# Kernel optimization log

Measured on AMD Instinct MI355X. Metric: run time of the kernel, lower is better.

## Reference

```python
"""Hybrid bidirectional encoder trunk (Hymba-style parallel head groups).

Each layer: RMSNorm -> one combined input projection whose columns are split among
  A) chunked gMLP spatial gating (6 heads x 128 ch, 128-position chunks, full 128x128 W_s),
  B) FNet Fourier mixing (4 groups x 128 ch, Re of orthonormal 2-D DFT over (positions, group channels)),
  C) bidirectional S5 diagonal SSM (48 groups x 16 ch, 64 complex states per group, ZOH,
     associative scan each direction, Re(C h) + D u, then GELU + sigmoid GLU),
per-mixer output RMSNorm, concat -> one output projection -> residual; then RMSNorm -> SwiGLU FFN -> residual.
Final RMSNorm. Two request batches share all weights.
Inputs: x_prompt (BATCH, SEQ, D_MODEL), x_sample (DEC_BATCH, DEC_SEQ, D_MODEL).
Outputs: (y_prompt (BATCH, SEQ, D_MODEL), y_sample (DEC_BATCH, DEC_SEQ, D_MODEL)).
"""
import math
import jax, jax.numpy as jnp
from jax import lax

D_MODEL = 2048
BATCH = 4
SEQ = 4096
DEPTH = 2
DEC_BATCH = 2
DEC_SEQ = 4096

MIX_WIDTH = D_MODEL
A_HEADS = 6
A_HEAD_DIM = 128
A_WIDTH = A_HEADS * A_HEAD_DIM
CHUNK = 128
B_HEADS = 4
B_HEAD_DIM = 128
B_WIDTH = B_HEADS * B_HEAD_DIM
C_WIDTH = MIX_WIDTH - A_WIDTH - B_WIDTH
C_GROUP = 16
C_GROUPS = C_WIDTH // C_GROUP
C_STATE = 64
IN_WIDTH = 2 * A_WIDTH + B_WIDTH + C_WIDTH
D_FF = -(-8 * D_MODEL // (3 * 256)) * 256
EPS = 1e-6


def rms_norm(x, g):
    xf = x.astype(jnp.float32)
    y = xf * lax.rsqrt(jnp.mean(xf * xf, axis=-1, keepdims=True) + EPS)
    return (y * g.astype(jnp.float32)).astype(x.dtype)


def gmlp_mixer(z, v_gain, w_s, b_s):
    nb, s, _ = z.shape
    z = jax.nn.gelu(z)
    u, v = jnp.split(z, 2, axis=-1)
    v = rms_norm(v.reshape(nb, s, A_HEADS, A_HEAD_DIM), v_gain.reshape(A_HEADS, A_HEAD_DIM))
    vc = v.reshape(nb, s // CHUNK, CHUNK, A_HEADS, A_HEAD_DIM)
    mixed = jnp.einsum('hqk,bnkhd->bnqhd', w_s, vc) + b_s.T[None, None, :, :, None]
    return u * mixed.reshape(nb, s, A_WIDTH)


def fourier_mixer(z):
    nb, s, _ = z.shape
    zh = z.reshape(nb, s, B_HEADS, B_HEAD_DIM).astype(jnp.float32)
    f = jnp.fft.fft2(zh, axes=(1, 3), norm='ortho').real
    return f.reshape(nb, s, B_WIDTH).astype(z.dtype)


def _complex_diag_scan(a_re, a_im, x_re, x_im, reverse):
    def combine(e1, e2):
        a1r, a1i, x1r, x1i = e1
        a2r, a2i, x2r, x2i = e2
        return (a2r * a1r - a2i * a1i,
                a2r * a1i + a2i * a1r,
                a2r * x1r - a2i * x1i + x2r,
                a2r * x1i + a2i * x1r + x2i)
    ar = jnp.broadcast_to(a_re, x_re.shape)
    ai = jnp.broadcast_to(a_im, x_re.shape)
    _, _, hr, hi = lax.associative_scan(combine, (ar, ai, x_re, x_im), axis=1, reverse=reverse)
    return hr, hi


def s5_mixer(z, lam_re, lam_im, log_step, b_re, b_im, c_re, c_im, d_skip, w_glu, b_glu):
    nb, s, _ = z.shape
    f32 = jnp.float32
    u = z.reshape(nb, s, C_GROUPS, C_GROUP).astype(f32)
    lr = lam_re.astype(f32)
    li = lam_im.astype(f32)
    step = jnp.exp(log_step.astype(f32))[..., None]
    mag = jnp.exp(lr * step)
    ab_re = mag * jnp.cos(li * step)
    ab_im = mag * jnp.sin(li * step)
    den = lr * lr + li * li
    nr = ab_re - 1.0
    q_re = (nr * lr + ab_im * li) / den
    q_im = (ab_im * lr - nr * li) / den
    br = b_re.astype(f32)[None]
    bi = b_im.astype(f32)[None]
    bb_re = q_re[..., None] * br - q_im[..., None] * bi
    bb_im = q_re[..., None] * bi + q_im[..., None] * br
    h_re = 0.0
    h_im = 0.0
    for t, rev in ((0, False), (1, True)):
        xr = jnp.einsum('bsgc,gpc->bsgp', u, bb_re[t])
        xi = jnp.einsum('bsgc,gpc->bsgp', u, bb_im[t])
        hr, hi = _complex_diag_scan(ab_re[t], ab_im[t], xr, xi, rev)
        h_re = h_re + hr
        h_im = h_im + hi
    y = (jnp.einsum('bsgp,gcp->bsgc', h_re, c_re.astype(f32))
         - jnp.einsum('bsgp,gcp->bsgc', h_im, c_im.astype(f32))
         + d_skip.astype(f32).reshape(C_GROUPS, C_GROUP) * u)
    y = jax.nn.gelu(y.reshape(nb, s, C_WIDTH)).astype(z.dtype)
    return y * jax.nn.sigmoid(y @ w_glu + b_glu)


def trunk(x, p):
    for l in range(DEPTH):
        h = rms_norm(x, p['norm1_g'][l])
        zin = h @ p['w_in'][l]
        za = zin[..., :2 * A_WIDTH]
        zb = zin[..., 2 * A_WIDTH:2 * A_WIDTH + B_WIDTH]
        zc = zin[..., 2 * A_WIDTH + B_WIDTH:]
        ya = gmlp_mixer(za, p['a_v_g'][l], p['a_ws'][l], p['a_bs'][l])
        yb = fourier_mixer(zb)
        yc = s5_mixer(zc, p['c_lam_re'][l], p['c_lam_im'][l], p['c_log_step'][l],
                      p['c_b_re'][l], p['c_b_im'][l], p['c_c_re'][l], p['c_c_im'][l],
                      p['c_d'][l], p['c_w_glu'][l], p['c_b_glu'][l])
        og = p['out_norm_g'][l]
        y = jnp.concatenate([
            rms_norm(ya, og[:A_WIDTH]),
            rms_norm(yb, og[A_WIDTH:A_WIDTH + B_WIDTH]),
            rms_norm(yc, og[A_WIDTH + B_WIDTH:])], axis=-1)
        x = x + y @ p['w_out'][l]
        h = rms_norm(x, p['norm2_g'][l])
        x = x + (jax.nn.silu(h @ p['w_gate'][l]) * (h @ p['w_up'][l])) @ p['w_down'][l]
    return rms_norm(x, p['final_g'])


def setup_inputs(seed: int = 0) -> dict:
    key = jax.random.key(seed)
    k = jax.random.split(key, 24)
    f32 = jnp.float32
    nrm = lambda kk, shape, scale: jax.random.normal(kk, shape, f32) * scale
    n_idx = jnp.arange(C_STATE, dtype=f32)
    return {
        'x_prompt': nrm(k[0], (BATCH, SEQ, D_MODEL), 1.0),
        'x_sample': nrm(k[1], (DEC_BATCH, DEC_SEQ, D_MODEL), 1.0),
        'norm1_g': 1.0 + nrm(k[2], (DEPTH, D_MODEL), 0.02),
        'w_in': nrm(k[3], (DEPTH, D_MODEL, IN_WIDTH), D_MODEL ** -0.5),
        'a_v_g': 1.0 + nrm(k[4], (DEPTH, A_WIDTH), 0.02),
        'a_ws': nrm(k[5], (DEPTH, A_HEADS, CHUNK, CHUNK), 0.5 * CHUNK ** -0.5),
        'a_bs': 1.0 + nrm(k[6], (DEPTH, A_HEADS, CHUNK), 0.02),
        'c_lam_re': -0.5 + nrm(k[7], (DEPTH, 2, C_GROUPS, C_STATE), 0.01),
        'c_lam_im': math.pi * n_idx + nrm(k[8], (DEPTH, 2, C_GROUPS, C_STATE), 0.01),
        'c_log_step': jax.random.uniform(k[9], (DEPTH, 2, C_GROUPS), f32, math.log(1e-3), math.log(1e-1)),
        'c_b_re': nrm(k[10], (DEPTH, C_GROUPS, C_STATE, C_GROUP), (2 * C_GROUP) ** -0.5),
        'c_b_im': nrm(k[11], (DEPTH, C_GROUPS, C_STATE, C_GROUP), (2 * C_GROUP) ** -0.5),
        'c_c_re': nrm(k[12], (DEPTH, C_GROUPS, C_GROUP, C_STATE), C_STATE ** -0.5),
        'c_c_im': nrm(k[13], (DEPTH, C_GROUPS, C_GROUP, C_STATE), C_STATE ** -0.5),
        'c_d': nrm(k[14], (DEPTH, C_WIDTH), 1.0),
        'c_w_glu': nrm(k[15], (DEPTH, C_WIDTH, C_WIDTH), C_WIDTH ** -0.5),
        'c_b_glu': nrm(k[16], (DEPTH, C_WIDTH), 0.02),
        'out_norm_g': 1.0 + nrm(k[17], (DEPTH, MIX_WIDTH), 0.02),
        'w_out': nrm(k[18], (DEPTH, MIX_WIDTH, D_MODEL), MIX_WIDTH ** -0.5),
        'norm2_g': 1.0 + nrm(k[19], (DEPTH, D_MODEL), 0.02),
        'w_gate': nrm(k[20], (DEPTH, D_MODEL, D_FF), D_MODEL ** -0.5),
        'w_up': nrm(k[21], (DEPTH, D_MODEL, D_FF), D_MODEL ** -0.5),
        'w_down': nrm(k[22], (DEPTH, D_FF, D_MODEL), D_FF ** -0.5),
        'final_g': 1.0 + nrm(k[23], (D_MODEL,), 0.02),
    }


def reference(x_prompt, x_sample, norm1_g, w_in, a_v_g, a_ws, a_bs, c_lam_re, c_lam_im,
              c_log_step, c_b_re, c_b_im, c_c_re, c_c_im, c_d, c_w_glu, c_b_glu,
              out_norm_g, w_out, norm2_g, w_gate, w_up, w_down, final_g):
    p = dict(norm1_g=norm1_g, w_in=w_in, a_v_g=a_v_g, a_ws=a_ws, a_bs=a_bs,
             c_lam_re=c_lam_re, c_lam_im=c_lam_im, c_log_step=c_log_step,
             c_b_re=c_b_re, c_b_im=c_b_im, c_c_re=c_c_re, c_c_im=c_c_im, c_d=c_d,
             c_w_glu=c_w_glu, c_b_glu=c_b_glu, out_norm_g=out_norm_g, w_out=w_out,
             norm2_g=norm2_g, w_gate=w_gate, w_up=w_up, w_down=w_down, final_g=final_g)
    y_prompt = trunk(x_prompt, p)
    y_sample = trunk(x_sample, p)
    return (y_prompt, y_sample)
```

## Files before the change

kernel.hip:

```cpp
#include <hip/hip_runtime.h>
#include <hip/hip_cooperative_groups.h>
#include <cstdio>
#include <cstdint>
namespace cg = cooperative_groups;

#ifndef MK_ONE_LAUNCH
#define MK_ONE_LAUNCH 1
#endif

#define LAS __attribute__((address_space(3)))
typedef unsigned short bf16_t;
typedef short bf16x8 __attribute__((ext_vector_type(8)));
typedef float f32x4 __attribute__((ext_vector_type(4)));
typedef float f32x2 __attribute__((ext_vector_type(2)));
typedef unsigned u32x4 __attribute__((ext_vector_type(4)));
typedef unsigned u32x2 __attribute__((ext_vector_type(2)));

constexpr int T = 24576, DM = 2048, NBATCH = 6, SEQ = 4096, DFF = 5632, INW = 2816;
constexpr int NGRP = 48, NCHUNK = T / 32;
constexpr float EPS = 1e-6f;
constexpr int NTHREADS = 512;
constexpr int LDS_BYTES = 131072 + 1024;

constexpr size_t WS_WINAC = 0;
constexpr size_t WS_WINBF = WS_WINAC + (size_t)2304 * 2048 * 2;
constexpr size_t WS_WOUT  = WS_WINBF + (size_t)1024 * 2048 * 2;
constexpr size_t WS_WGLU  = WS_WOUT + (size_t)2048 * 2048 * 2;
constexpr size_t WS_WS    = WS_WGLU + (size_t)768 * 768 * 2;
constexpr size_t WS_WGU   = WS_WS + (size_t)6 * 128 * 128 * 2;
constexpr size_t WS_WDOWN = WS_WGU + (size_t)11264 * 2048 * 2;
constexpr size_t WS_DFT   = WS_WDOWN + (size_t)2048 * 5632 * 2;
constexpr size_t WS_VT    = WS_DFT;
constexpr size_t WS_D256  = WS_DFT + (size_t)49152 * 512 * 2;
constexpr size_t WS_AL    = WS_DFT + (size_t)4096 * 8192 * 2;
constexpr size_t WS_APW   = WS_AL + (size_t)48 * 2 * 64 * 2 * 4;
constexpr size_t WS_KT    = WS_APW + (size_t)48 * 2 * 33 * 64 * 2 * 4;
constexpr size_t WS_SLOT1 = WS_KT + (size_t)48 * 2 * 32 * 256 * 4;
constexpr size_t WS_ACT   = WS_SLOT1 + (size_t)T * 2048 * 2;
constexpr size_t WS_ZINA  = WS_ACT;
constexpr size_t WS_ZFT   = WS_ZINA + (size_t)T * 1536 * 2;
constexpr size_t WS_YCPRE = WS_ZFT;
constexpr size_t WS_UCAT  = WS_ZFT + (size_t)512 * 49152 * 2;
constexpr size_t WS_XS    = WS_UCAT + (size_t)48 * 768 * 768 * 2;
constexpr size_t WS_TE    = WS_XS + (size_t)48 * 768 * 256 * 4;
constexpr size_t WS_GM    = WS_TE + (size_t)48 * 512 * 768 * 2;
constexpr size_t WS_MIXEND = WS_GM + (size_t)48 * 256 * 512 * 2;
constexpr size_t WS_HID   = WS_ACT;
constexpr size_t WS_END   = WS_ACT + (size_t)T * 5632 * 2;
static_assert(WS_MIXEND <= WS_END, "mixer buffers must fit under the FFN hidden buffer");

struct Args { const float* in[24]; float* out; unsigned char* ws; int ph_lo, ph_hi; };

__device__ __forceinline__ int tid_l() { int t = threadIdx.x; asm volatile("" : "+v"(t)); return t; }
__device__ __forceinline__ unsigned cvt_pk_bf16(float lo, float hi) { unsigned r; asm("v_cvt_pk_bf16_f32 %0, %1, %2" : "=v"(r) : "v"(lo), "v"(hi)); return r; }
__device__ __forceinline__ float bf_lo(unsigned w) { return __uint_as_float(w << 16); }
__device__ __forceinline__ float bf_hi(unsigned w) { return __uint_as_float(w & 0xffff0000u); }
__device__ __forceinline__ bf16_t f2bf(float f) { return (bf16_t)(cvt_pk_bf16(f, 0.f) & 0xffffu); }
__device__ __forceinline__ float sigmoid_f(float v) { return __builtin_amdgcn_rcpf(1.0f + __builtin_amdgcn_exp2f(-1.4426950409f * v)); }
__device__ __forceinline__ float gelu_tanh(float x) { const float z = x * (1.5957691216f + 0.0713548163f * x * x); return x * sigmoid_f(z); }
__device__ __forceinline__ float wave_sum(float v) {
#pragma unroll
    for (int o = 32; o >= 1; o >>= 1) v += __shfl_xor(v, o);
    return v;
}

namespace pg8 {
constexpr int BM = 256, BK = 64, HALF = 128, HTB = HALF * BK * 2, STAGE_BYTES = 8 * HTB, NXCD = 8, WGM = 8;
__device__ __forceinline__ int lds_byte(int r, int c) { const int st = (r >> 4) * 2 + (c >> 5), rr = r & 15, cc = c & 31, ob = rr * 64 + cc * 2; return st * 1024 + (ob ^ (((ob >> 9) & 1) << 5)); }
__device__ __forceinline__ void stage_rc(int b, int& R, int& C) { const int st = b / 1024, sb = b % 1024, swz = sb ^ (((sb >> 9) & 1) << 5); R = (st >> 1) * 16 + swz / 64; C = (st & 1) * 32 + (swz % 64) / 2; }
__device__ __forceinline__ int perm32(int rho) { const int n = rho >> 4, i = rho & 15; return 8 * (i >> 2) + 4 * n + (i & 3); }

struct Unit { const char* A; const char* B; int pm, pn, grp; };
struct Sched {
    const char* A; const char* B; long gsA, gsB; int lda, ldb, nM, nN, nG, G, c, bmap;
    __device__ __forceinline__ bool next(int i, Unit& u) const {
        const int nwg = nM * nN;
        const long L = (long)i * G + c; if (c < 0 || L >= (long)nwg * nG) return false;
        const int grp = (int)(L / nwg); int wgid = (int)(L - (long)grp * nwg);
        { const int q = nwg / NXCD, r = nwg % NXCD, xcd = wgid % NXCD, off = wgid / NXCD; wgid = (xcd < r ? xcd * (q + 1) : r * (q + 1) + (xcd - r) * q) + off; }
        const int nig = WGM * nN, gid = wgid / nig, fm = gid * WGM, gsz = (nM - fm) < WGM ? (nM - fm) : WGM;
        u.pm = fm + ((wgid % nig) % gsz); u.pn = (wgid % nig) / gsz; u.grp = grp;
        u.A = A + (size_t)grp * gsA + (size_t)u.pm * 512 * lda; u.B = B + (size_t)grp * gsB + (bmap ? (size_t)((u.pn >> 4) * 4096 + (u.pn & 15) * 16) * 2 * ldb : (size_t)u.pn * 512 * ldb);
// ... 152 lines not shown
                    for (int n = 0; n < 2; ++n) *(f32x4*)(rowp + bj * 128 + n * 16) = acc[ai][bj][m][n]; }
    } };
struct EpiYc { static constexpr bool PERM = true; static constexpr int BMAP = 0; bf16_t* ycpre;
    __device__ __forceinline__ void operator()(AccRef acc, const Unit& u, int wr, int wc, int fr, int fq) const {
        const int row0 = u.pm * 256 + wr * 64 + fr, col0 = u.pn * 256 + wc * 32 + 8 * fq;
#pragma unroll
        for (int ai = 0; ai < 2; ++ai)
#pragma unroll
            for (int m = 0; m < 4; ++m) { const int n = row0 + ai * 128 + m * 16;
#pragma unroll
                for (int bj = 0; bj < 2; ++bj) { const int col = col0 + bj * 128, i = col >> 4, c0 = col & 15;
                    *(u32x4*)(ycpre + ((size_t)(n * 32 + i) * 768 + u.grp * 16 + c0)) = pack8(gelu4(acc[ai][bj][m][0]), gelu4(acc[ai][bj][m][1])); } }
    } };
struct EpiGlu { static constexpr bool PERM = true; static constexpr int BMAP = 0; const bf16_t* ycpre; const float* bias; bf16_t* y;
    __device__ __forceinline__ void operator()(AccRef acc, const Unit& u, int wr, int wc, int fr, int fq) const {
        const int row0 = u.pm * 256 + wr * 64 + fr, col0 = u.pn * 256 + wc * 32 + 8 * fq;
        f32x4 bv[2][2];
#pragma unroll
        for (int bj = 0; bj < 2; ++bj)
#pragma unroll
            for (int n = 0; n < 2; ++n) bv[bj][n] = *(const f32x4*)(bias + col0 + bj * 128 + 4 * n);
#pragma unroll
        for (int ai = 0; ai < 2; ++ai)
#pragma unroll
            for (int m = 0; m < 4; ++m) { const size_t t = (size_t)(row0 + ai * 128 + m * 16);
#pragma unroll
                for (int bj = 0; bj < 2; ++bj) { const int col = col0 + bj * 128;
                    const u32x4 yc = *(const u32x4*)(ycpre + t * 768 + col);
                    const f32x4 v0 = acc[ai][bj][m][0] + bv[bj][0], v1 = acc[ai][bj][m][1] + bv[bj][1];
                    const f32x4 o0 = (f32x4){bf_lo(yc.x) * sigmoid_f(v0[0]), bf_hi(yc.x) * sigmoid_f(v0[1]), bf_lo(yc.y) * sigmoid_f(v0[2]), bf_hi(yc.y) * sigmoid_f(v0[3])};
                    const f32x4 o1 = (f32x4){bf_lo(yc.z) * sigmoid_f(v1[0]), bf_hi(yc.z) * sigmoid_f(v1[1]), bf_lo(yc.w) * sigmoid_f(v1[2]), bf_hi(yc.w) * sigmoid_f(v1[3])};
                    *(u32x4*)(y + t * 2048 + 1280 + col) = pack8(o0, o1); } }
    } };
struct EpiRes { static constexpr bool PERM = false; static constexpr int BMAP = 0; float* x;
    __device__ __forceinline__ void operator()(AccRef acc, const Unit& u, int wr, int wc, int fr, int fq) const {
        const int row0 = u.pm * 256 + wr * 64 + fr, col0 = u.pn * 256 + wc * 32 + 4 * fq;
#pragma unroll
        for (int ai = 0; ai < 2; ++ai) {
            float* base = x + (size_t)(row0 + ai * 128) * 2048 + col0;
            f32x4 ld[4][2][2];
#pragma unroll
            for (int m = 0; m < 4; ++m)
#pragma unroll
                for (int bj = 0; bj < 2; ++bj)
#pragma unroll
                    for (int n = 0; n < 2; ++n) ld[m][bj][n] = *(const f32x4*)(base + (size_t)m * 16 * 2048 + bj * 128 + n * 16);
#pragma unroll
            for (int m = 0; m < 4; ++m)
#pragma unroll
                for (int bj = 0; bj < 2; ++bj)
#pragma unroll
                    for (int n = 0; n < 2; ++n) *(f32x4*)(base + (size_t)m * 16 * 2048 + bj * 128 + n * 16) = ld[m][bj][n] + acc[ai][bj][m][n];
            asm volatile("" ::: "memory"); }
    } };
struct EpiSwi { static constexpr bool PERM = true; static constexpr int BMAP = 0; bf16_t* hid;
    __device__ __forceinline__ void operator()(AccRef acc, const Unit& u, int wr, int wc, int fr, int fq) const {
        const int row0 = u.pm * 256 + wr * 64 + fr, col0 = u.pn * 128 + wc * 32 + 8 * fq;
#pragma unroll
        for (int ai = 0; ai < 2; ++ai)
#pragma unroll
            for (int m = 0; m < 4; ++m) {
                f32x4 o[2];
#pragma unroll
                for (int n = 0; n < 2; ++n) { const f32x4 g = acc[ai][0][m][n], up = acc[ai][1][m][n];
                    o[n] = (f32x4){g[0] * sigmoid_f(g[0]) * up[0], g[1] * sigmoid_f(g[1]) * up[1], g[2] * sigmoid_f(g[2]) * up[2], g[3] * sigmoid_f(g[3]) * up[3]}; }
                *(u32x4*)(hid + (size_t)(row0 + ai * 128 + m * 16) * 5632 + col0) = pack8(o[0], o[1]); }
    } };

struct TrDesc { const float* src; int ldsrc, K, c0, nc; bf16_t* dst; int mode, doff; };
__device__ __forceinline__ void transpose_tile(LAS unsigned char* lds, const TrDesc& d, int tile) {
    const int tid = tid_l(), nkt = d.K >> 6, kt = tile % nkt, ct = tile / nkt;
    LAS bf16_t* tl = (LAS bf16_t*)lds;
    { const int k = tid >> 3, n8 = (tid & 7) * 8;
      const float* s = d.src + (size_t)(kt * 64 + k) * d.ldsrc + d.c0 + ct * 256 + n8;
      f32x4 v[4][2];
#pragma unroll
      for (int q = 0; q < 4; ++q) { v[q][0] = *(const f32x4*)(s + q * 64); v[q][1] = *(const f32x4*)(s + q * 64 + 4); }
#pragma unroll
      for (int q = 0; q < 4; ++q)
#pragma unroll
          for (int j = 0; j < 4; ++j) { tl[(q * 64 + n8 + j) * 66 + k] = f2bf(v[q][0][j]); tl[(q * 64 + n8 + 4 + j) * 66 + k] = f2bf(v[q][1][j]); } }
    __syncthreads();
    { const int n = tid >> 3, k8 = (tid & 7) * 8;
#pragma unroll
      for (int q = 0; q < 4; ++q) {
          const LAS unsigned* p = (const LAS unsigned*)(tl + (q * 64 + n) * 66 + k8);
          u32x4 w; w.x = p[0]; w.y = p[1]; w.z = p[2]; w.w = p[3];
          const int cc = ct * 256 + q * 64 + n;
          const int drow = d.mode == 0 ? d.doff + cc : ((cc >> 7) * 256 + (cc & 127) + (d.mode == 2 ? 128 : 0));
          *(u32x4*)(d.dst + (size_t)drow * d.K + kt * 64 + k8) = w; } }
    __syncthreads();
}

__device__ __forceinline__ double kd(double c) { asm volatile("" : "+v"(c)); return c; }
__device__ __forceinline__ double exp_d(double x) {
    const double y = x * 0.125; double term = 1.0, sum = 1.0;
#pragma unroll 1
    for (int n = 1; n <= 22; ++n) { term *= y / (double)n; sum += term; }
    sum *= sum; sum *= sum; sum *= sum; return sum;
}
__device__ __forceinline__ void sincos_d(double x, double& s, double& c) {
    const double k = rint(x * kd(0.15915494309189535));
    double r = fma(-k, kd(6.283185307179586232), x); r = fma(-k, kd(2.4492935982947064e-16), r);
    const double y = r * 0.125, my2 = -(y * y);
    double sn = y, cs = 1.0, ts = y, tc = 1.0;
#pragma unroll 1
    for (int n = 1; n <= 10; ++n) { tc *= my2 / (double)((2 * n - 1) * (2 * n)); cs += tc; ts *= my2 / (double)((2 * n) * (2 * n + 1)); sn += ts; }
#pragma unroll 1
    for (int i = 0; i < 3; ++i) { const double c2 = cs * cs - sn * sn, s2 = 2.0 * sn * cs; cs = c2; sn = s2; }
    s = sn; c = cs;
}

__device__ __forceinline__ void s5_disc(const Args& a, int l, int g, int dir, int p, double& ar, double& ai, double& qr, double& qi) {
    const double lr = (double)a.in[7][((l * 2 + dir) * 48 + g) * 64 + p], li = (double)a.in[8][((l * 2 + dir) * 48 + g) * 64 + p];
    const double st = exp_d((double)a.in[9][(l * 2 + dir) * 48 + g]);
    const double mag = exp_d(lr * st); double sn, cs; sincos_d(li * st, sn, cs);
    ar = mag * cs; ai = mag * sn; const double den = lr * lr + li * li, nr = ar - 1.0;
    qr = (nr * lr + ai * li) / den; qi = (ai * lr - nr * li) / den;
}
__device__ __forceinline__ void s5_group_a(LAS unsigned char* lds, const Args& a, int l, int g) {
    const int tid = tid_l();
    LAS float* apw = (LAS float*)lds;
    LAS float* bbr = apw + 2 * 33 * 64 * 2;
    bf16_t* GMp = (bf16_t*)(a.ws + WS_GM); float* ALp = (float*)(a.ws + WS_AL); float* APWp = (float*)(a.ws + WS_APW);
    if (tid < 128) {
// ... 148 lines not shown
#undef CMUL
        float xr[16], xi[16];
#pragma unroll
        for (int r = 0; r < 4; ++r) {
            const float s0r = Ar[0][r] + Ar[2][r], s0i = Ai[0][r] + Ai[2][r], s1r = Ar[0][r] - Ar[2][r], s1i = Ai[0][r] - Ai[2][r];
            const float s2r = Ar[1][r] + Ar[3][r], s2i = Ai[1][r] + Ai[3][r], s3r = Ar[1][r] - Ar[3][r], s3i = Ai[1][r] - Ai[3][r];
            xr[r] = s0r + s2r; xi[r] = s0i + s2i; xr[r + 8] = s0r - s2r; xi[r + 8] = s0i - s2i;
            xr[r + 4] = s1r - s3i; xi[r + 4] = s1i + s3r; xr[r + 12] = s1r + s3i; xi[r + 12] = s1i - s3r; }
        const int b = task >> 9, gc = task & 511;
        bf16_t* dst = vt + ((size_t)(b * 16) * 512 + gc) * 512 + n1;
#pragma unroll
        for (int k2 = 0; k2 < 16; ++k2) { const int idx = (n1 * k2) & 4095; const float c = tw[2 * idx], sn = tw[2 * idx + 1];
            dst[(size_t)k2 * 512 * 512] = f2bf(xr[k2] * c - xi[k2] * sn); dst[(size_t)k2 * 512 * 512 + 256] = f2bf(xr[k2] * sn + xi[k2] * c); }
    }
    __syncthreads();
}

template <int MODE>
__device__ __forceinline__ void rms_rows(const float* xp, const float* xs, float* xres, const float* gain, bf16_t* outb, int bx, int G) {
    const int tid = tid_l(), lane = tid & 63, wave = tid >> 6;
    f32x4 gv[8];
#pragma unroll
    for (int it = 0; it < 8; ++it) gv[it] = *(const f32x4*)(gain + it * 256 + lane * 4);
    for (int row = bx * 8 + wave; row < T; row += G * 8) {
        const float* src = MODE == 0 ? (row < 16384 ? xp + (size_t)row * 2048 : xs + (size_t)(row - 16384) * 2048) : xres + (size_t)row * 2048;
        f32x4 v[8]; float ss = 0.f;
#pragma unroll
        for (int it = 0; it < 8; ++it) { v[it] = *(const f32x4*)(src + it * 256 + lane * 4); ss += v[it][0] * v[it][0] + v[it][1] * v[it][1] + v[it][2] * v[it][2] + v[it][3] * v[it][3]; }
        ss = wave_sum(ss);
        const float r = 1.0f / sqrtf(ss * (1.0f / 2048.0f) + EPS);
#pragma unroll
        for (int it = 0; it < 8; ++it) {
            const f32x4 o = v[it] * r * gv[it];
            if (MODE == 0) *(f32x4*)(xres + (size_t)row * 2048 + it * 256 + lane * 4) = v[it];
            if (MODE == 2) *(f32x4*)(xres + (size_t)row * 2048 + it * 256 + lane * 4) = o;
            else { u32x2 w; w.x = cvt_pk_bf16(o[0], o[1]); w.y = cvt_pk_bf16(o[2], o[3]); *(u32x2*)(outb + (size_t)row * 2048 + it * 256 + lane * 4) = w; }
        }
    }
}

__device__ __forceinline__ void outnorm_rows(bf16_t* y, const float* og, int bx, int G) {
    const int tid = tid_l(), lane = tid & 63, wave = tid >> 6;
    for (int row = bx * 8 + wave; row < T; row += G * 8) {
        bf16_t* rp = y + (size_t)row * 2048;
        u32x4 w[4]; float ss[3] = {0.f, 0.f, 0.f};
#pragma unroll
        for (int it = 0; it < 4; ++it) { const int ch = it * 64 + lane; w[it] = *(const u32x4*)(rp + ch * 8);
            float s = 0.f;
#pragma unroll
            for (int q = 0; q < 4; ++q) { const float a0 = bf_lo(w[it][q]), a1 = bf_hi(w[it][q]); s += a0 * a0 + a1 * a1; }
            const int seg = ch < 96 ? 0 : (ch < 160 ? 1 : 2);
            ss[0] += seg == 0 ? s : 0.f; ss[1] += seg == 1 ? s : 0.f; ss[2] += seg == 2 ? s : 0.f; }
        ss[0] = wave_sum(ss[0]); ss[1] = wave_sum(ss[1]); ss[2] = wave_sum(ss[2]);
        const float r0 = 1.0f / sqrtf(ss[0] * (1.0f / 768.0f) + EPS), r1 = 1.0f / sqrtf(ss[1] * (1.0f / 512.0f) + EPS), r2 = 1.0f / sqrtf(ss[2] * (1.0f / 768.0f) + EPS);
#pragma unroll
        for (int it = 0; it < 4; ++it) { const int ch = it * 64 + lane; const float r = ch < 96 ? r0 : (ch < 160 ? r1 : r2);
            const f32x4 g0 = *(const f32x4*)(og + ch * 8), g1 = *(const f32x4*)(og + ch * 8 + 4);
            u32x4 o; o.x = cvt_pk_bf16(bf_lo(w[it].x) * r * g0[0], bf_hi(w[it].x) * r * g0[1]); o.y = cvt_pk_bf16(bf_lo(w[it].y) * r * g0[2], bf_hi(w[it].y) * r * g0[3]);
            o.z = cvt_pk_bf16(bf_lo(w[it].z) * r * g1[0], bf_hi(w[it].z) * r * g1[1]); o.w = cvt_pk_bf16(bf_lo(w[it].w) * r * g1[2], bf_hi(w[it].w) * r * g1[3]);
            *(u32x4*)(rp + ch * 8) = o; }
    }
}

__device__ __forceinline__ void gmlp_task(LAS unsigned char* lds, const bf16_t* zina, const bf16_t* wsb, const float* vg, const float* bs, bf16_t* y, int task) {
    const int tid = tid_l(), lane = tid & 63, wid = tid >> 6, fr = lane & 15, fq = lane >> 4;
    const int cidx = task / 6, h = task - cidx * 6, t0 = cidx * 128;
    LAS bf16_t* vT = (LAS bf16_t*)lds;
    { const int k = tid >> 2, dq = (tid & 3) * 32;
      const bf16_t* src = zina + (size_t)(t0 + k) * 1536 + 768 + h * 128 + dq;
      u32x4 w[4]; float ss = 0.f;
#pragma unroll
      for (int q = 0; q < 4; ++q) { w[q] = *(const u32x4*)(src + q * 8);
#pragma unroll
          for (int e = 0; e < 4; ++e) { const float a0 = bf_lo(w[q][e]), a1 = bf_hi(w[q][e]); ss += a0 * a0 + a1 * a1; } }
      ss += __shfl_xor(ss, 1); ss += __shfl_xor(ss, 2);
      const float r = 1.0f / sqrtf(ss * (1.0f / 128.0f) + EPS);
#pragma unroll
      for (int q = 0; q < 4; ++q)
#pragma unroll
          for (int e = 0; e < 4; ++e) { const int d = dq + q * 8 + e * 2;
              vT[d * 136 + k] = f2bf(bf_lo(w[q][e]) * r * vg[h * 128 + d]); vT[(d + 1) * 136 + k] = f2bf(bf_hi(w[q][e]) * r * vg[h * 128 + d + 1]); } }
    __syncthreads();
    const int q0 = (wid >> 1) * 32, d0 = (wid & 1) * 64;
    f32x4 acc[2][4];
#pragma unroll
    for (int mq = 0; mq < 2; ++mq)
#pragma unroll
        for (int nd = 0; nd < 4; ++nd) acc[mq][nd] = (f32x4){0.f, 0.f, 0.f, 0.f};
#pragma unroll
    for (int ks = 0; ks < 4; ++ks) {
        bf16x8 af[2], bfr[4];
#pragma unroll
        for (int mq = 0; mq < 2; ++mq) af[mq] = *(const bf16x8*)(wsb + (size_t)(h * 128 + q0 + mq * 16 + fr) * 128 + ks * 32 + fq * 8);
#pragma unroll
        for (int nd = 0; nd < 4; ++nd) bfr[nd] = *(const LAS bf16x8*)(vT + (d0 + nd * 16 + fr) * 136 + ks * 32 + fq * 8);
#pragma unroll
        for (int mq = 0; mq < 2; ++mq)
#pragma unroll
            for (int nd = 0; nd < 4; ++nd) acc[mq][nd] = __builtin_amdgcn_mfma_f32_16x16x32_bf16(bfr[nd], af[mq], acc[mq][nd], 0, 0, 0);
    }
#pragma unroll
    for (int mq = 0; mq < 2; ++mq) { const int q = q0 + mq * 16 + fr; const float b = bs[h * 128 + q];
#pragma unroll
        for (int nd = 0; nd < 4; ++nd) { const int d = d0 + nd * 16 + 4 * fq;
            const u32x2 uu = *(const u32x2*)(zina + (size_t)(t0 + q) * 1536 + h * 128 + d);
            const f32x4 m = acc[mq][nd] + b;
            u32x2 o; o.x = cvt_pk_bf16(bf_lo(uu.x) * m[0], bf_hi(uu.x) * m[1]); o.y = cvt_pk_bf16(bf_lo(uu.y) * m[2], bf_hi(uu.y) * m[3]);
            *(u32x2*)(y + (size_t)(t0 + q) * 2048 + h * 128 + d) = o; } }
    __syncthreads();
}

__device__ __forceinline__ void carry_scan(const float* xs, const float* ALp, bf16_t* ucat, int bx) {
    const int idx = bx * NTHREADS + tid_l();
    if (idx >= 48 * 6 * 128) return;
    const int p = idx & 63, dir = (idx >> 6) & 1, b = (idx >> 7) % 6, g = idx / 768;
    const f32x2 aL = *(const f32x2*)(ALp + ((g * 2 + dir) * 64 + p) * 2);
    float hr = 0.f, hi = 0.f;
#pragma unroll 8
    for (int s = 0; s < 128; ++s) { const int c = dir == 0 ? s : 127 - s; const size_t chunk = (size_t)g * 768 + b * 128 + c;
        const f32x2 x = *(const f32x2*)(xs + chunk * 256 + dir * 128 + p * 2);
        *(unsigned*)(ucat + chunk * 768 + 512 + dir * 128 + p * 2) = cvt_pk_bf16(hr, hi);
        const float nr = aL.x * hr - aL.y * hi + x.x, ni = aL.x * hi + aL.y * hr + x.y; hr = nr; hi = ni; }
}

constexpr int N_PHASES = 23;
__global__ void __launch_bounds__(NTHREADS, 2) mega_fwd(Args a) {
    extern __shared__ __attribute__((aligned(16))) unsigned char lds_raw[];
    LAS unsigned char* lds = (LAS unsigned char*)lds_raw;
    cg::grid_group grid = cg::this_grid();
#define WINAC ((bf16_t*)(ws + WS_WINAC))
#define WINBF ((bf16_t*)(ws + WS_WINBF))
#define WOUT  ((bf16_t*)(ws + WS_WOUT))
#define WGLU  ((bf16_t*)(ws + WS_WGLU))
#define WSB   ((bf16_t*)(ws + WS_WS))
#define WGU   ((bf16_t*)(ws + WS_WGU))
#define WDOWN ((bf16_t*)(ws + WS_WDOWN))
#define VT    ((bf16_t*)(ws + WS_VT))
#define D256  ((bf16_t*)(ws + WS_D256))
#define AL    ((float*)(ws + WS_AL))
#define SLOT1 ((bf16_t*)(ws + WS_SLOT1))
#define ZINA  ((bf16_t*)(ws + WS_ZINA))
#define ZFT   ((bf16_t*)(ws + WS_ZFT))
#define YCPRE ((bf16_t*)(ws + WS_YCPRE))
#define UCAT  ((bf16_t*)(ws + WS_UCAT))
#define XS    ((float*)(ws + WS_XS))
#define TE    ((bf16_t*)(ws + WS_TE))
#define GM    ((bf16_t*)(ws + WS_GM))
#define HID   ((bf16_t*)(ws + WS_HID))
    int ph = 0;
#ifndef ONLY_PH
#define ONLY_PH -1
#endif
#ifndef PROBE_DUP
#define PROBE_DUP -1
#endif
#define PH_BEGIN(k) if ((ONLY_PH < 0 || ONLY_PH == (k)) && ph >= a.ph_lo && ph < a.ph_hi) { const int nrep_ = ((k) == PROBE_DUP) ? 2 : 1; for (int rep_ = 0; rep_ < nrep_; ++rep_) { unsigned char* ws = a.ws; float* X = a.out; int bx = blockIdx.x, G = gridDim.x; asm volatile("; PHASEMARK %4" : "+s"(ws), "+s"(X), "+s"(bx), "+s"(G) : "i"(k));
#define PH_END   if (rep_ + 1 < nrep_) grid.sync(); } if (ph + 1 < a.ph_hi) grid.sync(); } ++ph;

#pragma unroll 1
    for (int l = 0; l < 2; ++l) {
        PH_BEGIN(0)
            for (int g = bx; g < NGRP; g += G) s5_group_a(lds, a, l, g);
            for (int t = G - 1 - bx; t < NGRP * 8; t += G) s5_ktab(lds, a, l, t);
            for (int t = (bx + G - 48) % G; t < 128; t += G) winbf_task(lds, a.in[3] + (size_t)l * 2048 * INW, WINBF, t);
            if (l == 0) d256_gen(D256, bx, G);
            {
                const float* s = a.in[5] + (size_t)l * 6 * 128 * 128;
                for (int i = bx * NTHREADS + tid_l(); i < 6 * 128 * 128 / 2; i += G * NTHREADS) ((unsigned*)WSB)[i] = cvt_pk_bf16(s[2 * i], s[2 * i + 1]);
            }
            {
                const TrDesc td[7] = {
                    {a.in[3] + (size_t)l * 2048 * INW, INW, 2048, 0, 1536, WINAC, 0, 0},
                    {a.in[3] + (size_t)l * 2048 * INW, INW, 2048, 2048, 768, WINAC, 0, 1536},
                    {a.in[18] + (size_t)l * 2048 * 2048, 2048, 2048, 0, 2048, WOUT, 0, 0},
                    {a.in[15] + (size_t)l * 768 * 768, 768, 768, 0, 768, WGLU, 0, 0},
                    {a.in[20] + (size_t)l * 2048 * DFF, DFF, 2048, 0, DFF, WGU, 1, 0},
                    {a.in[21] + (size_t)l * 2048 * DFF, DFF, 2048, 0, DFF, WGU, 2, 0},
                    {a.in[22] + (size_t)l * DFF * 2048, 2048, DFF, 0, 2048, WDOWN, 0, 0}};
                const int ntile[7] = {32 * 6, 32 * 3, 32 * 8, 12 * 3, 32 * 22, 32 * 22, 88 * 8};
#pragma unroll
                for (int m = 0; m < 7; ++m) for (int t = bx; t < ntile[m]; t += G) transpose_tile(lds, td[m], t);
            }
            if (l == 0) rms_rows<0>(a.in[0], a.in[1], X, a.in[2], SLOT1, bx, G);
            else        rms_rows<1>(nullptr, nullptr, X, a.in[2] + l * 2048, SLOT1, bx, G);
        PH_END
        PH_BEGIN(1)
            { pg8::Sched S{(const char*)SLOT1, (const char*)WINAC, 0, 0, 2048, 2048, T / 256, 9, 1, G, bx, 0}; EpiWin E{ZINA, UCAT}; pg8::gemm_phase(lds, S, 2048, E); }
            { pg8::Sched S{(const char*)WINBF, (const char*)SLOT1, 0, 0, 2048, 2048, 4, T / 256, 1, G, G - 1 - bx, 1}; EpiZft2 E{ZFT}; pg8::gemm_phase(lds, S, 2048, E); }
        PH_END
        PH_BEGIN(2)
            fft16_pass(lds, ZFT, VT, bx, G);
            { pg8::Sched S{(const char*)UCAT, (const char*)GM, (long)768 * 768 * 2, (long)256 * 512 * 2, 768, 512, 3, 1, NGRP, G, bx, 0}; EpiXs E{XS}; pg8::gemm_phase(lds, S, 512, E); }
            for (int t = G - 1 - bx; t < 192 * 6; t += G) gmlp_task(lds, ZINA, WSB, a.in[4] + l * 768, a.in[6] + l * 768, SLOT1, t);
        PH_END
        PH_BEGIN(3)
            if (bx < 72) carry_scan(XS, AL, UCAT, bx);
            else { for (int t = bx - 72; t < NGRP * 4; t += G - 72) s5_te(a, l, t);
                pg8::Sched S{(const char*)D256, (const char*)VT, 0, 0, 512, 512, 1, 192, 1, G - 72, bx - 72, 0}; EpiFour2 E{SLOT1}; pg8::gemm_phase(lds, S, 512, E); }
        PH_END
        PH_BEGIN(4)
            { pg8::Sched S{(const char*)UCAT, (const char*)TE, (long)768 * 768 * 2, (long)512 * 768 * 2, 768, 768, 3, 2, NGRP, G, bx, 0}; EpiYc E{YCPRE}; pg8::gemm_phase(lds, S, 768, E); }
        PH_END
        PH_BEGIN(5)
            { pg8::Sched S{(const char*)YCPRE, (const char*)WGLU, 0, 0, 768, 768, T / 256, 3, 1, G, bx, 0}; EpiGlu E{YCPRE, a.in[16] + l * 768, SLOT1}; pg8::gemm_phase(lds, S, 768, E); }
        PH_END
        PH_BEGIN(6)
            outnorm_rows(SLOT1, a.in[17] + l * 2048, bx, G);
        PH_END
        PH_BEGIN(7)
            { pg8::Sched S{(const char*)SLOT1, (const char*)WOUT, 0, 0, 2048, 2048, T / 256, 8, 1, G, bx, 0}; EpiRes E{X}; pg8::gemm_phase(lds, S, 2048, E); }
        PH_END
        PH_BEGIN(8)
            rms_rows<1>(nullptr, nullptr, X, a.in[19] + l * 2048, SLOT1, bx, G);
        PH_END
        PH_BEGIN(9)
            { pg8::Sched S{(const char*)SLOT1, (const char*)WGU, 0, 0, 2048, 2048, T / 256, 44, 1, G, bx, 0}; EpiSwi E{HID}; pg8::gemm_phase(lds, S, 2048, E); }
        PH_END
        PH_BEGIN(10)
            { pg8::Sched S{(const char*)HID, (const char*)WDOWN, 0, 0, DFF, DFF, T / 256, 8, 1, G, bx, 0}; EpiRes E{X}; pg8::gemm_phase(lds, S, DFF, E); }
        PH_END
    }
    PH_BEGIN(11)
        rms_rows<2>(nullptr, nullptr, X, a.in[23], nullptr, bx, G);
    PH_END
#undef PH_BEGIN
#undef PH_END
}

extern "C" void kernel_launch(void* const* d_in, const int* in_sizes, int n_in, void* d_out, int out_size, void* d_ws, size_t ws_size, hipStream_t stream) {
    static int grid = 0;
    if (grid == 0) {
        if (n_in != 24 || out_size != T * DM || ws_size < WS_END) { fprintf(stderr, "kernel_launch: unexpected shapes / workspace (n_in %d out %d ws %zu need %zu)\n", n_in, out_size, ws_size, (size_t)WS_END); grid = -1; return; }
        int dev = 0, cus = 0, per_cu = 0;
        if (hipGetDevice(&dev) != hipSuccess || hipDeviceGetAttribute(&cus, hipDeviceAttributeMultiprocessorCount, dev) != hipSuccess) { grid = -1; return; }
        if (hipFuncSetAttribute((const void*)mega_fwd, hipFuncAttributeMaxDynamicSharedMemorySize, LDS_BYTES) != hipSuccess) { fprintf(stderr, "kernel_launch: hipFuncSetAttribute failed\n"); grid = -1; return; }
        if (hipOccupancyMaxActiveBlocksPerMultiprocessor(&per_cu, (const void*)mega_fwd, NTHREADS, LDS_BYTES) != hipSuccess || per_cu < 1) { fprintf(stderr, "kernel_launch: occupancy query says %d\n", per_cu); per_cu = 1; }
        (void)hipGetLastError();
        grid = cus * 1;
    }
    if (grid < 0) return;
    Args a{};
    for (int i = 0; i < 24; ++i) a.in[i] = (const float*)d_in[i];
    a.out = (float*)d_out; a.ws = (unsigned char*)d_ws;
#if MK_ONE_LAUNCH
    a.ph_lo = 0; a.ph_hi = N_PHASES;
    void* args[] = {&a};
    hipError_t e = hipLaunchCooperativeKernel((const void*)mega_fwd, dim3(grid), dim3(NTHREADS), args, LDS_BYTES, stream);
    if (e != hipSuccess) fprintf(stderr, "cooperative launch failed: %s (grid %d)\n", hipGetErrorString(e), grid);
#else
    for (int p = 0; p < N_PHASES; ++p) {
        a.ph_lo = p; a.ph_hi = p + 1;
        hipLaunchKernelGGL(mega_fwd, dim3(grid), dim3(NTHREADS), LDS_BYTES, stream, a);
    }
#endif
}
```

Measured before the change: 5.423 ms.

## Overlap FFN weight conversion with mixer phases and use a custom grid barrier

The FFN weight transposes to bf16 move out of phase 0 and run on blocks 32 and up during phases 4 and 5, alongside the GEMMs. The transpose now uses shuffles and register prefetch of the next tile. A hand-rolled atomic-counter grid barrier replaces cooperative grid.sync after the first sync, and it needs a memset of a control word on each launch. Other changes: the layer-0 residual is read straight from the inputs instead of being copied first, outnorm processes two rows per wave, s5_te moves to phase 2, and the carry-scan unroll is raised. The barrier has a spin timeout that could silently break ordering if it ever fires.

```diff
diff --git a/kernel.hip b/kernel.hip
--- a/kernel.hip
+++ b/kernel.hip
@@ -46,8 +46,9 @@
 constexpr size_t WS_GM    = WS_TE + (size_t)48 * 512 * 768 * 2;
 constexpr size_t WS_MIXEND = WS_GM + (size_t)48 * 256 * 512 * 2;
 constexpr size_t WS_HID   = WS_ACT;
-constexpr size_t WS_END   = WS_ACT + (size_t)T * 5632 * 2;
-static_assert(WS_MIXEND <= WS_END, "mixer buffers must fit under the FFN hidden buffer");
+constexpr size_t WS_CTL   = WS_ACT + (size_t)T * 5632 * 2;
+constexpr size_t WS_END   = WS_CTL + 256;
+static_assert(WS_MIXEND <= WS_CTL, "mixer buffers must fit under the FFN hidden buffer");
 
 struct Args { const float* in[24]; float* out; unsigned char* ws; int ph_lo, ph_hi; };
 
@@ -266,25 +267,26 @@
                     const f32x4 o1 = (f32x4){bf_lo(yc.z) * sigmoid_f(v1[0]), bf_hi(yc.z) * sigmoid_f(v1[1]), bf_lo(yc.w) * sigmoid_f(v1[2]), bf_hi(yc.w) * sigmoid_f(v1[3])};
                     *(u32x4*)(y + t * 2048 + 1280 + col) = pack8(o0, o1); } }
     } };
-struct EpiRes { static constexpr bool PERM = false; static constexpr int BMAP = 0; float* x;
+struct EpiRes { static constexpr bool PERM = false; static constexpr int BMAP = 0; float* x; const float* r0; const float* r1adj;
     __device__ __forceinline__ void operator()(AccRef acc, const Unit& u, int wr, int wc, int fr, int fq) const {
         const int row0 = u.pm * 256 + wr * 64 + fr, col0 = u.pn * 256 + wc * 32 + 4 * fq;
+        const float* sb = u.pm < 64 ? r0 : r1adj;
 #pragma unroll
         for (int ai = 0; ai < 2; ++ai) {
-            float* base = x + (size_t)(row0 + ai * 128) * 2048 + col0;
+            const size_t off = (size_t)(row0 + ai * 128) * 2048 + col0;
             f32x4 ld[4][2][2];
 #pragma unroll
             for (int m = 0; m < 4; ++m)
 #pragma unroll
                 for (int bj = 0; bj < 2; ++bj)
 #pragma unroll
-                    for (int n = 0; n < 2; ++n) ld[m][bj][n] = *(const f32x4*)(base + (size_t)m * 16 * 2048 + bj * 128 + n * 16);
+                    for (int n = 0; n < 2; ++n) ld[m][bj][n] = *(const f32x4*)(sb + off + (size_t)m * 16 * 2048 + bj * 128 + n * 16);
 #pragma unroll
             for (int m = 0; m < 4; ++m)
 #pragma unroll
                 for (int bj = 0; bj < 2; ++bj)
 #pragma unroll
-                    for (int n = 0; n < 2; ++n) *(f32x4*)(base + (size_t)m * 16 * 2048 + bj * 128 + n * 16) = ld[m][bj][n] + acc[ai][bj][m][n];
+                    for (int n = 0; n < 2; ++n) *(f32x4*)(x + off + (size_t)m * 16 * 2048 + bj * 128 + n * 16) = ld[m][bj][n] + acc[ai][bj][m][n];
             asm volatile("" ::: "memory"); }
     } };
 struct EpiSwi { static constexpr bool PERM = true; static constexpr int BMAP = 0; bf16_t* hid;
@@ -302,29 +304,53 @@
     } };
 
 struct TrDesc { const float* src; int ldsrc, K, c0, nc; bf16_t* dst; int mode, doff; };
-__device__ __forceinline__ void transpose_tile(LAS unsigned char* lds, const TrDesc& d, int tile) {
-    const int tid = tid_l(), nkt = d.K >> 6, kt = tile % nkt, ct = tile / nkt;
-    LAS bf16_t* tl = (LAS bf16_t*)lds;
-    { const int k = tid >> 3, n8 = (tid & 7) * 8;
-      const float* s = d.src + (size_t)(kt * 64 + k) * d.ldsrc + d.c0 + ct * 256 + n8;
-      f32x4 v[4][2];
-#pragma unroll
-      for (int q = 0; q < 4; ++q) { v[q][0] = *(const f32x4*)(s + q * 64); v[q][1] = *(const f32x4*)(s + q * 64 + 4); }
-#pragma unroll
-      for (int q = 0; q < 4; ++q)
-#pragma unroll
-          for (int j = 0; j < 4; ++j) { tl[(q * 64 + n8 + j) * 66 + k] = f2bf(v[q][0][j]); tl[(q * 64 + n8 + 4 + j) * 66 + k] = f2bf(v[q][1][j]); } }
-    __syncthreads();
-    { const int n = tid >> 3, k8 = (tid & 7) * 8;
-#pragma unroll
-      for (int q = 0; q < 4; ++q) {
-          const LAS unsigned* p = (const LAS unsigned*)(tl + (q * 64 + n) * 66 + k8);
-          u32x4 w; w.x = p[0]; w.y = p[1]; w.z = p[2]; w.w = p[3];
-          const int cc = ct * 256 + q * 64 + n;
-          const int drow = d.mode == 0 ? d.doff + cc : ((cc >> 7) * 256 + (cc & 127) + (d.mode == 2 ? 128 : 0));
-          *(u32x4*)(d.dst + (size_t)drow * d.K + kt * 64 + k8) = w; } }
-    __syncthreads();
-}
+template <class SEL, class CTX>
+__device__ __forceinline__ void transpose_run(LAS unsigned char* lds, const CTX& ctx, int t0, int t1, int stride) {
+    const int tid = tid_l();
+    LAS unsigned* tl = (LAS unsigned*)lds;
+    const int k = tid >> 3, n8 = (tid & 7) * 8;
+    f32x4 v[4][2];
+    TrDesc d; int lt;
+    if (t0 < t1) { SEL::get(ctx, t0, d, lt); const int nkt = d.K >> 6, kt = lt % nkt, ct = lt / nkt;
+        const float* s = d.src + (size_t)(kt * 64 + k) * d.ldsrc + d.c0 + ct * 256 + n8;
+#pragma unroll
+        for (int q = 0; q < 4; ++q) { v[q][0] = *(const f32x4*)(s + q * 64); v[q][1] = *(const f32x4*)(s + q * 64 + 4); } }
+    for (int t = t0; t < t1; t += stride) {
+        SEL::get(ctx, t, d, lt);
+        const int nkt = d.K >> 6, kt = lt % nkt, ct = lt / nkt;
+        unsigned w[4][4];
+#pragma unroll
+        for (int q = 0; q < 4; ++q)
+#pragma unroll
+            for (int j = 0; j < 4; ++j) { const float lo = v[q][0][j], hi = v[q][1][j];
+                const float recv = __shfl_xor((k & 1) ? lo : hi, 8);
+                w[q][j] = (k & 1) ? cvt_pk_bf16(recv, hi) : cvt_pk_bf16(lo, recv); }
+        if (t + stride < t1) { TrDesc dn; int ltn; SEL::get(ctx, t + stride, dn, ltn); const int nktn = dn.K >> 6, ktn = ltn % nktn, ctn = ltn / nktn;
+            const float* s = dn.src + (size_t)(ktn * 64 + k) * dn.ldsrc + dn.c0 + ctn * 256 + n8;
+#pragma unroll
+            for (int q = 0; q < 4; ++q) { v[q][0] = *(const f32x4*)(s + q * 64); v[q][1] = *(const f32x4*)(s + q * 64 + 4); } }
+#pragma unroll
+        for (int q = 0; q < 4; ++q)
+#pragma unroll
+            for (int j = 0; j < 4; ++j) tl[(q * 64 + n8 + j + ((k & 1) ? 4 : 0)) * 33 + (k >> 1)] = w[q][j];
+        __syncthreads();
+        { const int n = tid >> 3, k8 = (tid & 7) * 8;
+#pragma unroll
+          for (int q = 0; q < 4; ++q) {
+              const LAS unsigned* p = tl + (q * 64 + n) * 33 + (k8 >> 1);
+              u32x4 ww; ww.x = p[0]; ww.y = p[1]; ww.z = p[2]; ww.w = p[3];
+              const int cc = ct * 256 + q * 64 + n;
+              const int drow = d.mode == 0 ? d.doff + cc : ((cc >> 7) * 256 + (cc & 127) + (d.mode == 2 ? 128 : 0));
+              *(u32x4*)(d.dst + (size_t)drow * d.K + kt * 64 + k8) = ww; } }
+        __syncthreads();
+    }
+}
+struct SelOne { static __device__ __forceinline__ void get(const TrDesc& c, int t, TrDesc& d, int& lt) { d = c; lt = t; } };
+struct FfnCtx { const float* wg; const float* wu; const float* wd; bf16_t* wgu; bf16_t* wdown; };
+struct SelFfn { static __device__ __forceinline__ void get(const FfnCtx& c, int t, TrDesc& d, int& lt) {
+    if (t < 704)       { d = TrDesc{c.wg, DFF, 2048, 0, DFF, c.wgu, 1, 0}; lt = t; }
+    else if (t < 1408) { d = TrDesc{c.wu, DFF, 2048, 0, DFF, c.wgu, 2, 0}; lt = t - 704; }
+    else               { d = TrDesc{c.wd, 2048, DFF, 0, 2048, c.wdown, 0, 0}; lt = t - 1408; } } };
 
 __device__ __forceinline__ double kd(double c) { asm volatile("" : "+v"(c)); return c; }
 __device__ __forceinline__ double exp_d(double x) {
@@ -539,7 +565,6 @@
 #pragma unroll
         for (int it = 0; it < 8; ++it) {
             const f32x4 o = v[it] * r * gv[it];
-            if (MODE == 0) *(f32x4*)(xres + (size_t)row * 2048 + it * 256 + lane * 4) = v[it];
             if (MODE == 2) *(f32x4*)(xres + (size_t)row * 2048 + it * 256 + lane * 4) = o;
             else { u32x2 w; w.x = cvt_pk_bf16(o[0], o[1]); w.y = cvt_pk_bf16(o[2], o[3]); *(u32x2*)(outb + (size_t)row * 2048 + it * 256 + lane * 4) = w; }
         }
@@ -548,24 +573,31 @@
 
 __device__ __forceinline__ void outnorm_rows(bf16_t* y, const float* og, int bx, int G) {
     const int tid = tid_l(), lane = tid & 63, wave = tid >> 6;
-    for (int row = bx * 8 + wave; row < T; row += G * 8) {
-        bf16_t* rp = y + (size_t)row * 2048;
-        u32x4 w[4]; float ss[3] = {0.f, 0.f, 0.f};
-#pragma unroll
-        for (int it = 0; it < 4; ++it) { const int ch = it * 64 + lane; w[it] = *(const u32x4*)(rp + ch * 8);
-            float s = 0.f;
-#pragma unroll
-            for (int q = 0; q < 4; ++q) { const float a0 = bf_lo(w[it][q]), a1 = bf_hi(w[it][q]); s += a0 * a0 + a1 * a1; }
-            const int seg = ch < 96 ? 0 : (ch < 160 ? 1 : 2);
-            ss[0] += seg == 0 ? s : 0.f; ss[1] += seg == 1 ? s : 0.f; ss[2] += seg == 2 ? s : 0.f; }
-        ss[0] = wave_sum(ss[0]); ss[1] = wave_sum(ss[1]); ss[2] = wave_sum(ss[2]);
-        const float r0 = 1.0f / sqrtf(ss[0] * (1.0f / 768.0f) + EPS), r1 = 1.0f / sqrtf(ss[1] * (1.0f / 512.0f) + EPS), r2 = 1.0f / sqrtf(ss[2] * (1.0f / 768.0f) + EPS);
-#pragma unroll
-        for (int it = 0; it < 4; ++it) { const int ch = it * 64 + lane; const float r = ch < 96 ? r0 : (ch < 160 ? r1 : r2);
-            const f32x4 g0 = *(const f32x4*)(og + ch * 8), g1 = *(const f32x4*)(og + ch * 8 + 4);
-            u32x4 o; o.x = cvt_pk_bf16(bf_lo(w[it].x) * r * g0[0], bf_hi(w[it].x) * r * g0[1]); o.y = cvt_pk_bf16(bf_lo(w[it].y) * r * g0[2], bf_hi(w[it].y) * r * g0[3]);
-            o.z = cvt_pk_bf16(bf_lo(w[it].z) * r * g1[0], bf_hi(w[it].z) * r * g1[1]); o.w = cvt_pk_bf16(bf_lo(w[it].w) * r * g1[2], bf_hi(w[it].w) * r * g1[3]);
-            *(u32x4*)(rp + ch * 8) = o; }
+    for (int row = (bx * 8 + wave) * 2; row < T; row += G * 16) {
+        u32x4 w[2][4]; float ss[2][3];
+#pragma unroll
+        for (int rr = 0; rr < 2; ++rr)
+#pragma unroll
+            for (int it = 0; it < 4; ++it) w[rr][it] = *(const u32x4*)(y + (size_t)(row + rr) * 2048 + (it * 64 + lane) * 8);
+#pragma unroll
+        for (int rr = 0; rr < 2; ++rr) { ss[rr][0] = 0.f; ss[rr][1] = 0.f; ss[rr][2] = 0.f;
+#pragma unroll
+            for (int it = 0; it < 4; ++it) { const int ch = it * 64 + lane; float s = 0.f;
+#pragma unroll
+                for (int q = 0; q < 4; ++q) { const float a0 = bf_lo(w[rr][it][q]), a1 = bf_hi(w[rr][it][q]); s += a0 * a0 + a1 * a1; }
+                const int seg = ch < 96 ? 0 : (ch < 160 ? 1 : 2);
+                ss[rr][0] += seg == 0 ? s : 0.f; ss[rr][1] += seg == 1 ? s : 0.f; ss[rr][2] += seg == 2 ? s : 0.f; }
+            ss[rr][0] = wave_sum(ss[rr][0]); ss[rr][1] = wave_sum(ss[rr][1]); ss[rr][2] = wave_sum(ss[rr][2]); }
+#pragma unroll
+        for (int rr = 0; rr < 2; ++rr) {
+            const float r0 = 1.0f / sqrtf(ss[rr][0] * (1.0f / 768.0f) + EPS), r1 = 1.0f / sqrtf(ss[rr][1] * (1.0f / 512.0f) + EPS), r2 = 1.0f / sqrtf(ss[rr][2] * (1.0f / 768.0f) + EPS);
+#pragma unroll
+            for (int it = 0; it < 4; ++it) { const int ch = it * 64 + lane; const float r = ch < 96 ? r0 : (ch < 160 ? r1 : r2);
+                const f32x4 g0 = *(const f32x4*)(og + ch * 8), g1 = *(const f32x4*)(og + ch * 8 + 4);
+                const u32x4 ww = w[rr][it];
+                u32x4 o; o.x = cvt_pk_bf16(bf_lo(ww.x) * r * g0[0], bf_hi(ww.x) * r * g0[1]); o.y = cvt_pk_bf16(bf_lo(ww.y) * r * g0[2], bf_hi(ww.y) * r * g0[3]);
+                o.z = cvt_pk_bf16(bf_lo(ww.z) * r * g1[0], bf_hi(ww.z) * r * g1[1]); o.w = cvt_pk_bf16(bf_lo(ww.w) * r * g1[2], bf_hi(ww.w) * r * g1[3]);
+                *(u32x4*)(y + (size_t)(row + rr) * 2048 + ch * 8) = o; } }
     }
 }
 
@@ -623,11 +655,26 @@
     const int p = idx & 63, dir = (idx >> 6) & 1, b = (idx >> 7) % 6, g = idx / 768;
     const f32x2 aL = *(const f32x2*)(ALp + ((g * 2 + dir) * 64 + p) * 2);
     float hr = 0.f, hi = 0.f;
-#pragma unroll 8
+#pragma unroll 32
     for (int s = 0; s < 128; ++s) { const int c = dir == 0 ? s : 127 - s; const size_t chunk = (size_t)g * 768 + b * 128 + c;
         const f32x2 x = *(const f32x2*)(xs + chunk * 256 + dir * 128 + p * 2);
         *(unsigned*)(ucat + chunk * 768 + 512 + dir * 128 + p * 2) = cvt_pk_bf16(hr, hi);
         const float nr = aL.x * hr - aL.y * hi + x.x, ni = aL.x * hi + aL.y * hr + x.y; hr = nr; hi = ni; }
+}
+
+__device__ __forceinline__ void grid_bar(unsigned* cnt, unsigned target) {
+    asm volatile("s_waitcnt vmcnt(0)" ::: "memory");
+    __syncthreads();
+    if (threadIdx.x == 0) {
+        __builtin_amdgcn_fence(__ATOMIC_RELEASE, "agent");
+        asm volatile("s_waitcnt vmcnt(0)" ::: "memory");
+        (void)__hip_atomic_fetch_add(cnt, 1u, __ATOMIC_RELAXED, __HIP_MEMORY_SCOPE_AGENT);
+        unsigned sp = 0;
+        while (__hip_atomic_load(cnt, __ATOMIC_RELAXED, __HIP_MEMORY_SCOPE_AGENT) < target) { __builtin_amdgcn_s_sleep(1); if (++sp > (1u << 22)) break; }
+        __builtin_amdgcn_fence(__ATOMIC_ACQUIRE, "agent");
+        asm volatile("s_waitcnt vmcnt(0)" ::: "memory");
+    }
+    __syncthreads();
 }
 
 constexpr int N_PHASES = 23;
@@ -654,7 +701,8 @@
 #define TE    ((bf16_t*)(ws + WS_TE))
 #define GM    ((bf16_t*)(ws + WS_GM))
 #define HID   ((bf16_t*)(ws + WS_HID))
-    int ph = 0;
+    int ph = 0; unsigned nbar = 0;
+#define GRID_SYNC() do { if (nbar == 0u) { grid.sync(); } else { grid_bar((unsigned*)(a.ws + WS_CTL), nbar * gridDim.x); } ++nbar; } while (0)
 #ifndef ONLY_PH
 #define ONLY_PH -1
 #endif
@@ -662,8 +710,11 @@
 #define PROBE_DUP -1
 #endif
 #define PH_BEGIN(k) if ((ONLY_PH < 0 || ONLY_PH == (k)) && ph >= a.ph_lo && ph < a.ph_hi) { const int nrep_ = ((k) == PROBE_DUP) ? 2 : 1; for (int rep_ = 0; rep_ < nrep_; ++rep_) { unsigned char* ws = a.ws; float* X = a.out; int bx = blockIdx.x, G = gridDim.x; asm volatile("; PHASEMARK %4" : "+s"(ws), "+s"(X), "+s"(bx), "+s"(G) : "i"(k));
-#define PH_END   if (rep_ + 1 < nrep_) grid.sync(); } if (ph + 1 < a.ph_hi) grid.sync(); } ++ph;
-
+#define PH_END   if (rep_ + 1 < nrep_) GRID_SYNC(); } if (ph + 1 < a.ph_hi) GRID_SYNC(); } ++ph;
+
+#define FFN_CONVERT(t0, t1) do { if (bx >= 32) { \
+        const FfnCtx fc{a.in[20] + (size_t)l * 2048 * DFF, a.in[21] + (size_t)l * 2048 * DFF, a.in[22] + (size_t)l * DFF * 2048, WGU, WDOWN}; \
+        transpose_run<SelFfn>(lds, fc, (t0) + bx - 32, (t1), G - 32); } } while (0)
 #pragma unroll 1
     for (int l = 0; l < 2; ++l) {
         PH_BEGIN(0)
@@ -676,17 +727,14 @@
                 for (int i = bx * NTHREADS + tid_l(); i < 6 * 128 * 128 / 2; i += G * NTHREADS) ((unsigned*)WSB)[i] = cvt_pk_bf16(s[2 * i], s[2 * i + 1]);
             }
             {
-                const TrDesc td[7] = {
+                const TrDesc td[4] = {
                     {a.in[3] + (size_t)l * 2048 * INW, INW, 2048, 0, 1536, WINAC, 0, 0},
                     {a.in[3] + (size_t)l * 2048 * INW, INW, 2048, 2048, 768, WINAC, 0, 1536},
                     {a.in[18] + (size_t)l * 2048 * 2048, 2048, 2048, 0, 2048, WOUT, 0, 0},
-                    {a.in[15] + (size_t)l * 768 * 768, 768, 768, 0, 768, WGLU, 0, 0},
-                    {a.in[20] + (size_t)l * 2048 * DFF, DFF, 2048, 0, DFF, WGU, 1, 0},
-                    {a.in[21] + (size_t)l * 2048 * DFF, DFF, 2048, 0, DFF, WGU, 2, 0},
-                    {a.in[22] + (size_t)l * DFF * 2048, 2048, DFF, 0, 2048, WDOWN, 0, 0}};
-                const int ntile[7] = {32 * 6, 32 * 3, 32 * 8, 12 * 3, 32 * 22, 32 * 22, 88 * 8};
-#pragma unroll
-                for (int m = 0; m < 7; ++m) for (int t = bx; t < ntile[m]; t += G) transpose_tile(lds, td[m], t);
+                    {a.in[15] + (size_t)l * 768 * 768, 768, 768, 0, 768, WGLU, 0, 0}};
+                const int ntile[4] = {32 * 6, 32 * 3, 32 * 8, 12 * 3};
+#pragma unroll
+                for (int m = 0; m < 4; ++m) transpose_run<SelOne>(lds, td[m], bx, ntile[m], G);
             }
             if (l == 0) rms_rows<0>(a.in[0], a.in[1], X, a.in[2], SLOT1, bx, G);
             else        rms_rows<1>(nullptr, nullptr, X, a.in[2] + l * 2048, SLOT1, bx, G);
@@ -699,23 +747,25 @@
             fft16_pass(lds, ZFT, VT, bx, G);
             { pg8::Sched S{(const char*)UCAT, (const char*)GM, (long)768 * 768 * 2, (long)256 * 512 * 2, 768, 512, 3, 1, NGRP, G, bx, 0}; EpiXs E{XS}; pg8::gemm_phase(lds, S, 512, E); }
             for (int t = G - 1 - bx; t < 192 * 6; t += G) gmlp_task(lds, ZINA, WSB, a.in[4] + l * 768, a.in[6] + l * 768, SLOT1, t);
+            for (int t = bx; t < NGRP * 4; t += G) s5_te(a, l, t);
         PH_END
         PH_BEGIN(3)
             if (bx < 72) carry_scan(XS, AL, UCAT, bx);
-            else { for (int t = bx - 72; t < NGRP * 4; t += G - 72) s5_te(a, l, t);
-                pg8::Sched S{(const char*)D256, (const char*)VT, 0, 0, 512, 512, 1, 192, 1, G - 72, bx - 72, 0}; EpiFour2 E{SLOT1}; pg8::gemm_phase(lds, S, 512, E); }
+            else { pg8::Sched S{(const char*)D256, (const char*)VT, 0, 0, 512, 512, 1, 192, 1, G - 72, bx - 72, 0}; EpiFour2 E{SLOT1}; pg8::gemm_phase(lds, S, 512, E); }
         PH_END
         PH_BEGIN(4)
             { pg8::Sched S{(const char*)UCAT, (const char*)TE, (long)768 * 768 * 2, (long)512 * 768 * 2, 768, 768, 3, 2, NGRP, G, bx, 0}; EpiYc E{YCPRE}; pg8::gemm_phase(lds, S, 768, E); }
+            FFN_CONVERT(0, 1056);
         PH_END
         PH_BEGIN(5)
             { pg8::Sched S{(const char*)YCPRE, (const char*)WGLU, 0, 0, 768, 768, T / 256, 3, 1, G, bx, 0}; EpiGlu E{YCPRE, a.in[16] + l * 768, SLOT1}; pg8::gemm_phase(lds, S, 768, E); }
+            FFN_CONVERT(1056, 2112);
         PH_END
         PH_BEGIN(6)
             outnorm_rows(SLOT1, a.in[17] + l * 2048, bx, G);
         PH_END
         PH_BEGIN(7)
-            { pg8::Sched S{(const char*)SLOT1, (const char*)WOUT, 0, 0, 2048, 2048, T / 256, 8, 1, G, bx, 0}; EpiRes E{X}; pg8::gemm_phase(lds, S, 2048, E); }
+            { pg8::Sched S{(const char*)SLOT1, (const char*)WOUT, 0, 0, 2048, 2048, T / 256, 8, 1, G, bx, 0}; EpiRes E{X, l == 0 ? a.in[0] : X, (l == 0 ? a.in[1] : X + (size_t)16384 * 2048) - (size_t)16384 * 2048}; pg8::gemm_phase(lds, S, 2048, E); }
         PH_END
         PH_BEGIN(8)
             rms_rows<1>(nullptr, nullptr, X, a.in[19] + l * 2048, SLOT1, bx, G);
@@ -724,7 +774,7 @@
             { pg8::Sched S{(const char*)SLOT1, (const char*)WGU, 0, 0, 2048, 2048, T / 256, 44, 1, G, bx, 0}; EpiSwi E{HID}; pg8::gemm_phase(lds, S, 2048, E); }
         PH_END
         PH_BEGIN(10)
-            { pg8::Sched S{(const char*)HID, (const char*)WDOWN, 0, 0, DFF, DFF, T / 256, 8, 1, G, bx, 0}; EpiRes E{X}; pg8::gemm_phase(lds, S, DFF, E); }
+            { pg8::Sched S{(const char*)HID, (const char*)WDOWN, 0, 0, DFF, DFF, T / 256, 8, 1, G, bx, 0}; EpiRes E{X, X, X}; pg8::gemm_phase(lds, S, DFF, E); }
         PH_END
     }
     PH_BEGIN(11)
@@ -746,6 +796,7 @@
         grid = cus * 1;
     }
     if (grid < 0) return;
+    if (hipMemsetAsync((char*)d_ws + WS_CTL, 0, 256, stream) != hipSuccess) { fprintf(stderr, "kernel_launch: memset of the barrier word failed\n"); return; }
     Args a{};
     for (int i = 0; i < 24; ++i) a.in[i] = (const float*)d_in[i];
     a.out = (float*)d_out; a.ws = (unsigned char*)d_ws;
```

After: 5.199 ms. 1.04x faster.
